# Optimization experiments

Hardware: AMD Instinct MI355X
Metric: run time of the kernel (lower is better)

## Reference

```python
import jax, jax.numpy as jnp
from jax import lax

D_MODEL = 2048
BATCH = 4
SEQ = 4096
DEPTH = 2

GRID_W = 64
CTX_LEN = 256
N_MIXERS = 2
N_RWKV_LAYERS = (DEPTH + N_MIXERS - 1) // N_MIXERS
N_MLA_LAYERS = DEPTH // N_MIXERS
RMS_EPS = 1e-6
RWKV_HEAD = 64
RWKV_HEADS = D_MODEL // RWKV_HEAD
DECAY_LORA = 96
ICLR_LORA = 96
GATE_LORA = 256
GN_EPS = 64e-5
MLA_HEADS = 16
Q_LORA = 512
KV_LORA = 512
QK_NOPE = 128
QK_ROPE = 64
V_HEAD = 128
MLA_SCALE = (QK_NOPE + QK_ROPE) ** -0.5
ROPE_THETA = 10000.0
ROPE_PAIRS_PER_AXIS = QK_ROPE // 4
Q_BLOCK = 128
D_FF = 5632
CONV_W = 3


def rmsnorm(x, g):
    xf = x.astype(jnp.float32)
    y = xf * lax.rsqrt(jnp.mean(xf * xf, axis=-1, keepdims=True) + RMS_EPS)
    return y.astype(x.dtype) * g


def modulate(h, shift, scale):
    return h * (1.0 + scale) + shift


def shift_prev_next(h):
    z = jnp.zeros_like(h[:, :1])
    prev = jnp.concatenate([z, h[:, :-1]], axis=1)
    nxt = jnp.concatenate([h[:, 1:], z], axis=1)
    return prev, nxt


def l2_normalize(t):
    tf = t.astype(jnp.float32)
    n = jnp.sqrt(jnp.sum(tf * tf, axis=-1, keepdims=True))
    return (tf / jnp.maximum(n, 1e-12)).astype(t.dtype)


def rwkv_project(h, mu, wr, wk, wv, w0, w1, w2, a0, a1, a2, g1, g2, k_k, k_a):
    B, L, _ = h.shape
    heads = lambda t: t.reshape(B, L, RWKV_HEADS, RWKV_HEAD)
    prev, nxt = shift_prev_next(h)
    xx = 0.5 * (prev + nxt) - h
    xr, xw, xk, xv, xa, xg = (h + xx * mu[j] for j in range(6))
    r = heads(xr @ wr)
    k = xk @ wk
    v = heads(xv @ wv)
    g = jax.nn.sigmoid(xg @ g1) @ g2
    kk = l2_normalize(heads(k * k_k))
    dirs = []
    for d in range(2):
        w_log = -jax.nn.softplus(-(w0[d] + jnp.tanh(xw @ w1[d]) @ w2[d])) - 0.5
        decay = jnp.exp(-jnp.exp(w_log.astype(jnp.float32)))
        a = jax.nn.sigmoid(a0[d] + (xa @ a1[d]) @ a2[d])
        kd = heads(k * (1.0 + (a - 1.0) * k_a))
        dirs.append((heads(decay), kd, kk * heads(a)))
    return r, v, g, kk, dirs


def rwkv7_scan(S0, r, w, k, v, a, b, reverse):
    xs = tuple(jnp.moveaxis(t.astype(jnp.float32), 1, 0) for t in (r, w, k, v, a, b))

    def step(S, inp):
        rt, wt, kt, vt, at, bt = inp
        sa = jnp.einsum('bhvk,bhk->bhv', S, at)
        S = S * wt[:, :, None, :] + sa[..., :, None] * bt[:, :, None, :] + vt[..., :, None] * kt[:, :, None, :]
        return S, jnp.einsum('bhvk,bhk->bhv', S, rt)

    S, ys = lax.scan(step, S0, xs, reverse=reverse)
    return S, jnp.moveaxis(ys, 0, 1)


def rwkv_readout(y, r, ks, v, g, r_k, gn_w, gn_b, wo):
    B, L, H, N = r.shape
    mean = jnp.mean(y, axis=-1, keepdims=True)
    var = jnp.mean((y - mean) ** 2, axis=-1, keepdims=True)
    yn = ((y - mean) * lax.rsqrt(var + GN_EPS)).astype(r.dtype).reshape(B, L, H * N) * gn_w + gn_b
    bonus = (jnp.sum(r * ks[0] * r_k, axis=-1, keepdims=True)
             + jnp.sum(r * ks[1] * r_k, axis=-1, keepdims=True)) * v
    return ((yn + bonus.reshape(B, L, H * N)) * g) @ wo


def rwkv_mixer(h_ctx, h_lat, need_ctx, mu, wr, wk, wv, wo, w0, w1, w2, a0, a1, a2, g1, g2,
               k_k, k_a, r_k, gn_w, gn_b):
    proj = lambda h: rwkv_project(h, mu, wr, wk, wv, w0, w1, w2, a0, a1, a2, g1, g2, k_k, k_a)
    rc, vc, gc, kkc, dc = proj(h_ctx)
    rl, vl, gl, kkl, dl = proj(h_lat)
    B = h_lat.shape[0]
    S0 = jnp.zeros((B, RWKV_HEADS, RWKV_HEAD, RWKV_HEAD), jnp.float32)
    ys_c, ys_l = [], []
    for d, rev in enumerate((False, True)):
        wc, kc, bc = dc[d]
        wl, kl, bl = dl[d]
        S_ctx, yc = rwkv7_scan(S0, rc, wc, kc, vc, -kkc, bc, rev)
        _, yl = rwkv7_scan(S_ctx, rl, wl, kl, vl, -kkl, bl, rev)
        ys_c.append(yc)
        ys_l.append(yl)
    out_l = rwkv_readout(ys_l[0] + ys_l[1], rl, (dl[0][1], dl[1][1]), vl, gl, r_k, gn_w, gn_b, wo)
    out_c = None
    if need_ctx:
        out_c = rwkv_readout(ys_c[0] + ys_c[1], rc, (dc[0][1], dc[1][1]), vc, gc, r_k, gn_w, gn_b, wo)
    return out_l, out_c


def rope_half(x, cos, sin):
    x1, x2 = jnp.split(x, 2, axis=-1)
    return jnp.concatenate([x1 * cos - x2 * sin, x2 * cos + x1 * sin], axis=-1)


def axial_rope(x, cos_r, sin_r, cos_c, sin_c):
    xr, xc = jnp.split(x, 2, axis=-1)
    return jnp.concatenate([rope_half(xr, cos_r, sin_r), rope_half(xc, cos_c, sin_c)], axis=-1)


def mla_project(h, wdown, qnorm, kvnorm, wuq, wukv, rope):
    B, L, _ = h.shape
    c_q, c_kv, k_rope = jnp.split(h @ wdown, [Q_LORA, Q_LORA + KV_LORA], axis=-1)
    q = (rmsnorm(c_q, qnorm) @ wuq).reshape(B, L, MLA_HEADS, QK_NOPE + QK_ROPE)
    kv = (rmsnorm(c_kv, kvnorm) @ wukv).reshape(B, L, MLA_HEADS, QK_NOPE + V_HEAD)
    q_nope, q_rope = jnp.split(q, [QK_NOPE], axis=-1)
    k_nope, v = jnp.split(kv, [QK_NOPE], axis=-1)
    if rope is not None:
        q_rope = axial_rope(q_rope, *(t[:, None, :] for t in rope))
        k_rope = axial_rope(k_rope, *rope)
    return q_nope, q_rope, k_nope, k_rope, v


def mla_attend(q_nope, q_rope, k_nope, k_rope, v):
    s = (jnp.einsum('bqhd,bkhd->bhqk', q_nope, k_nope)
         + jnp.einsum('bqhr,bkr->bhqk', q_rope, k_rope))
    p = jax.nn.softmax(s.astype(jnp.float32) * MLA_SCALE, axis=-1).astype(v.dtype)
    return jnp.einsum('bhqk,bkhd->bqhd', p, v)


def mla_mixer(h_ctx, h_lat, need_ctx, rope, wdown, qnorm, kvnorm, wuq, wukv, wo):
    qn_c, qr_c, kn_c, kr_c, v_c = mla_project(h_ctx, wdown, qnorm, kvnorm, wuq, wukv, None)
    qn_l, qr_l, kn_l, kr_l, v_l = mla_project(h_lat, wdown, qnorm, kvnorm, wuq, wukv, rope)
    kn = jnp.concatenate([kn_c, kn_l], axis=1)
    kr = jnp.concatenate([kr_c, kr_l], axis=1)
    v = jnp.concatenate([v_c, v_l], axis=1)
    B, L = h_lat.shape[0], h_lat.shape[1]
    nb = L // Q_BLOCK
    to_blocks = lambda t: jnp.moveaxis(t.reshape(B, nb, Q_BLOCK, *t.shape[2:]), 1, 0)
    o = lax.map(lambda qb: mla_attend(qb[0], qb[1], kn, kr, v), (to_blocks(qn_l), to_blocks(qr_l)))
    o = jnp.moveaxis(o, 0, 1).reshape(B, L, MLA_HEADS * V_HEAD)
    out_l = o @ wo
    out_c = None
    if need_ctx:
        oc = mla_attend(qn_c, qr_c, kn_c, kr_c, v_c)
        out_c = oc.reshape(B, h_ctx.shape[1], MLA_HEADS * V_HEAD) @ wo
    return out_l, out_c


def conv_ffn(h, wup, conv_w, conv_b, wdown):
    gate, val = jnp.split(h @ wup, 2, axis=-1)
    prev, nxt = shift_prev_next(gate)
    gate = prev * conv_w[0] + gate * conv_w[1] + nxt * conv_w[2] + conv_b
    return (jax.nn.silu(gate) * val) @ wdown


def setup_inputs(seed: int = 0) -> dict:
    key = jax.random.key(seed)
    ks = iter(jax.random.split(key, 48))
    f32 = jnp.float32
    D, H, N, NA, NB = D_MODEL, RWKV_HEADS, RWKV_HEAD, N_RWKV_LAYERS, N_MLA_LAYERS

    def nrm(shape, scale):
        return jax.random.normal(next(ks), shape, f32) * scale

    def gain(shape):
        return 1.0 + nrm(shape, 0.02)

    decay_base = -6.0 + 5.0 * jnp.linspace(0.0, 1.0, D, dtype=f32) ** 1.5
    return {
        "x": nrm((BATCH, SEQ, D), 1.0),
        "c": nrm((BATCH, D), 1.0),
        "ctx": nrm((BATCH, CTX_LEN, D), 1.0),
        "c_ctx": nrm((D,), 1.0),
        "ada_w": nrm((DEPTH, D, 6 * D), 0.5 * D ** -0.5),
        "ada_b": nrm((DEPTH, 6 * D), 0.02),
        "norm_g": gain((DEPTH, 2, D)),
        "final_g": gain((D,)),
        "rk_mu": jax.random.uniform(next(ks), (NA, 6, D), f32),
        "rk_wr": nrm((NA, D, D), D ** -0.5),
        "rk_wk": nrm((NA, D, D), D ** -0.5),
        "rk_wv": nrm((NA, D, D), D ** -0.5),
        "rk_wo": nrm((NA, D, D), D ** -0.5),
        "rk_w0": decay_base + nrm((NA, 2, D), 0.1),
        "rk_w1": nrm((NA, 2, D, DECAY_LORA), D ** -0.5),
        "rk_w2": nrm((NA, 2, DECAY_LORA, D), 0.1 * DECAY_LORA ** -0.5),
        "rk_a0": nrm((NA, 2, D), 0.1),
        "rk_a1": nrm((NA, 2, D, ICLR_LORA), D ** -0.5),
        "rk_a2": nrm((NA, 2, ICLR_LORA, D), 0.1 * ICLR_LORA ** -0.5),
        "rk_g1": nrm((NA, D, GATE_LORA), D ** -0.5),
        "rk_g2": nrm((NA, GATE_LORA, D), GATE_LORA ** -0.5),
        "rk_kk": 0.85 + nrm((NA, D), 0.02),
        "rk_ka": gain((NA, D)),
        "rk_rk": nrm((NA, H, N), 0.1),
        "rk_gn_w": gain((NA, D)),
        "rk_gn_b": nrm((NA, D), 0.02),
        "ml_wdown": nrm((NB, D, Q_LORA + KV_LORA + QK_ROPE), D ** -0.5),
        "ml_qnorm": gain((NB, Q_LORA)),
        "ml_kvnorm": gain((NB, KV_LORA)),
        "ml_wuq": nrm((NB, Q_LORA, MLA_HEADS * (QK_NOPE + QK_ROPE)), Q_LORA ** -0.5),
        "ml_wukv": nrm((NB, KV_LORA, MLA_HEADS * (QK_NOPE + V_HEAD)), KV_LORA ** -0.5),
        "ml_wo": nrm((NB, MLA_HEADS * V_HEAD, D), (MLA_HEADS * V_HEAD) ** -0.5),
        "ff_wup": nrm((DEPTH, D, 2 * D_FF), D ** -0.5),
        "ff_conv": nrm((DEPTH, CONV_W, D_FF), 0.5),
        "ff_convb": nrm((DEPTH, D_FF), 0.02),
        "ff_wdown": nrm((DEPTH, D_FF, D), D_FF ** -0.5),
    }


def reference(x, c, ctx, c_ctx, ada_w, ada_b, norm_g, final_g,
              rk_mu, rk_wr, rk_wk, rk_wv, rk_wo, rk_w0, rk_w1, rk_w2, rk_a0, rk_a1, rk_a2,
              rk_g1, rk_g2, rk_kk, rk_ka, rk_rk, rk_gn_w, rk_gn_b,
              ml_wdown, ml_qnorm, ml_kvnorm, ml_wuq, ml_wukv, ml_wo,
              ff_wup, ff_conv, ff_convb, ff_wdown):
    n_lat = x.shape[1]
    rows = n_lat // GRID_W
    row = jnp.broadcast_to(jnp.arange(rows)[:, None], (rows, GRID_W)).reshape(-1)
    col = jnp.broadcast_to(jnp.arange(GRID_W)[None, :], (rows, GRID_W)).reshape(-1)
    inv_freq = jnp.float32(ROPE_THETA) ** (-jnp.arange(ROPE_PAIRS_PER_AXIS, dtype=jnp.float32) / ROPE_PAIRS_PER_AXIS)
    ang_r = row.astype(jnp.float32)[:, None] * inv_freq
    ang_c = col.astype(jnp.float32)[:, None] * inv_freq
    rope = (jnp.cos(ang_r).astype(x.dtype), jnp.sin(ang_r).astype(x.dtype),
            jnp.cos(ang_c).astype(x.dtype), jnp.sin(ang_c).astype(x.dtype))

    s_ctx = ctx
    for i in range(DEPTH):
        last = i == DEPTH - 1
        m_lat = jax.nn.silu(c) @ ada_w[i] + ada_b[i]
        m_ctx = jax.nn.silu(c_ctx) @ ada_w[i] + ada_b[i]
        sh1, sc1, gt1, sh2, sc2, gt2 = (t[:, None, :] for t in jnp.split(m_lat, 6, axis=-1))
        csh1, csc1, cgt1, csh2, csc2, cgt2 = jnp.split(m_ctx, 6, axis=-1)
# ... rest of the reference not shown
```

## Files before the change

kernel.hip:

```cpp
#include <hip/hip_runtime.h>
#include <hip/hip_cooperative_groups.h>
#include <cstdio>
#include <cstdint>
namespace cg = cooperative_groups;

#define LAS __attribute__((address_space(3)))
typedef unsigned short bf16_t;
typedef short bf16x8 __attribute__((ext_vector_type(8)));
typedef short s16x4 __attribute__((ext_vector_type(4)));
typedef float f32x4 __attribute__((ext_vector_type(4)));
typedef float f32x2 __attribute__((ext_vector_type(2)));
typedef float f32x16 __attribute__((ext_vector_type(16)));
typedef unsigned u32x4 __attribute__((ext_vector_type(4)));
typedef unsigned u32x2 __attribute__((ext_vector_type(2)));

constexpr int D = 2048, NL = 16384, NC = 1024, T = NL + NC, SEQ = 4096, CTXL = 256, DFF = 5632, MODW = 12288;
constexpr size_t MiB = 1u << 20;
constexpr size_t WS_MOD = 0;
constexpr size_t WS_BAR = 512 * 1024;
constexpr size_t WS_XC = 1 * MiB;
constexpr size_t WS_W = 9 * MiB;
constexpr size_t WS_BIG = 115 * MiB;
constexpr size_t WS_KV = 523 * MiB;
constexpr size_t WS_GF = WS_BIG + 32 * MiB;
// ... 67 lines not shown
    if (E.mode == 4) {
        bf16_t* Gf = (bf16_t*)E.o0; bf16_t* RAW = (bf16_t*)E.o1; bf16_t* VAL = (bf16_t*)E.o2;
        const int ch0 = u.pn * HALF + wc * 32 + 8 * fq;
        f32x4 cw0[2], cw1[2], cw2[2], cbb[2];
#pragma unroll
        for (int n = 0; n < 2; ++n) { cw0[n] = *(const f32x4*)(E.b0 + ch0 + 4 * n); cw1[n] = *(const f32x4*)(E.b0 + DFF + ch0 + 4 * n); cw2[n] = *(const f32x4*)(E.b0 + 2 * DFF + ch0 + 4 * n); cbb[n] = *(const f32x4*)(E.b1 + ch0 + 4 * n); }
#pragma unroll
        for (int ai = 0; ai < 2; ++ai) {
            const int rowb = u.pm * BM + ai * HALF + wr * 64, blk = rowb >> 6;
#pragma unroll
            for (int m = 0; m < 4; ++m) {
                float o[8];
#pragma unroll
                for (int n = 0; n < 2; ++n) {
                    const f32x4 c0 = cw0[n], c1 = cw1[n], c2 = cw2[n], cbv = cbb[n];
#pragma unroll
                    for (int e = 0; e < 4; ++e) {
                        const float gc = acc[ai][0][m][n][e];
                        const float gp = m > 0 ? acc[ai][0][m > 0 ? m - 1 : 0][n][e] : dpp_mov<0x121>(acc[ai][0][3][n][e]);
                        const float gn = m < 3 ? acc[ai][0][m < 3 ? m + 1 : 3][n][e] : dpp_mov<0x12F>(acc[ai][0][0][n][e]);
                        const float gt = gp * c0[e] + gc * c1[e] + gn * c2[e] + cbv[e];
                        o[4 * n + e] = gt * __builtin_amdgcn_rcpf(1.0f + __expf(-gt)) * acc[ai][1][m][n][e];
                    }
                }
                u32x4 w; w.x = cvt_pk_bf16(o[0], o[1]); w.y = cvt_pk_bf16(o[2], o[3]); w.z = cvt_pk_bf16(o[4], o[5]); w.w = cvt_pk_bf16(o[6], o[7]);
                *(u32x4*)(Gf + (size_t)(rowb + 4 * fr + m) * DFF + ch0) = w;
                {
                    const int br = 4 * fr + m;
                    const int slot = br == 0 ? 0 : br == 1 ? 1 : br == 62 ? 2 : br == 63 ? 3 : -1;
                    if (slot >= 0) {
                        u32x4 g; g.x = cvt_pk_bf16(acc[ai][0][m][0][0], acc[ai][0][m][0][1]); g.y = cvt_pk_bf16(acc[ai][0][m][0][2], acc[ai][0][m][0][3]);
                        g.z = cvt_pk_bf16(acc[ai][0][m][1][0], acc[ai][0][m][1][1]); g.w = cvt_pk_bf16(acc[ai][0][m][1][2], acc[ai][0][m][1][3]);
                        *(u32x4*)(RAW + ((size_t)blk * 4 + slot) * DFF + ch0) = g;
                        if (slot == 0 || slot == 3) {
                            u32x4 vv; vv.x = cvt_pk_bf16(acc[ai][1][m][0][0], acc[ai][1][m][0][1]); vv.y = cvt_pk_bf16(acc[ai][1][m][0][2], acc[ai][1][m][0][3]);
                            vv.z = cvt_pk_bf16(acc[ai][1][m][1][0], acc[ai][1][m][1][1]); vv.w = cvt_pk_bf16(acc[ai][1][m][1][2], acc[ai][1][m][1][3]);
                            *(u32x4*)(VAL + ((size_t)blk * 2 + (slot ? 1 : 0)) * DFF + ch0) = vv;
                        }
                    }
                }
                asm volatile("" ::: "memory");
            }
        }
        return;
    }
    if (E.mode <= 1) {
        unsigned short* base = (u.z == 1 && E.o1) ? (unsigned short*)E.o1 : (u.z == 2 && E.o2) ? (unsigned short*)E.o2 : (unsigned short*)E.o0 + (size_t)u.z * E.sCz;
        const int row0 = u.pm * BM + wr * 64 + fr, col0 = u.pn * BM + wc * 32 + 8 * fq;
        const int act = E.mode == 0 ? ((E.acts >> (4 * u.z)) & 15) : 0;
        f32x4 bv[2][2];
#pragma unroll
        for (int bj = 0; bj < 2; ++bj)
#pragma unroll
            for (int n = 0; n < 2; ++n) bv[bj][n] = (f32x4){0.f, 0.f, 0.f, 0.f};
        if (E.mode == 1) {
            const int zz = u.z + E.acts;
            const float* bp = (zz < 2 ? E.b0 + zz * D : E.b1 + (zz - 2) * D) + col0;
#pragma unroll
            for (int bj = 0; bj < 2; ++bj)
#pragma unroll
                for (int n = 0; n < 2; ++n) bv[bj][n] = *(const f32x4*)(bp + bj * HALF + 4 * n);
        }
#pragma unroll
        for (int ai = 0; ai < 2; ++ai)
#pragma unroll
            for (int m = 0; m < 4; ++m) {
                unsigned short* rowp = base + (size_t)(row0 + ai * HALF + m * 16) * E.ldc + col0;
#pragma unroll
                for (int bj = 0; bj < 2; ++bj) {
                    f32x4 v0 = acc[ai][bj][m][0] + bv[bj][0], v1 = acc[ai][bj][m][1] + bv[bj][1];
                    u32x4 w;
                    if (E.mode == 0) {
                        if (act == 1) {
#pragma unroll
                            for (int e = 0; e < 4; ++e) { v0[e] = tanhf_(v0[e]); v1[e] = tanhf_(v1[e]); }
                        } else if (act == 2) {
#pragma unroll
                            for (int e = 0; e < 4; ++e) { v0[e] = sigmoidf_(v0[e]); v1[e] = sigmoidf_(v1[e]); }
                        }
                        w.x = cvt_pk_bf16(v0[0], v0[1]); w.y = cvt_pk_bf16(v0[2], v0[3]); w.z = cvt_pk_bf16(v1[0], v1[1]); w.w = cvt_pk_bf16(v1[2], v1[3]);
                    } else {
                        const float sc = (u.z + E.acts < 2) ? 0.6065306597126334f : 1.0f;
#pragma unroll
                        for (int e = 0; e < 4; ++e) { v0[e] = sc * sigmoidf_(v0[e]); v1[e] = sc * sigmoidf_(v1[e]); }
                        w.x = cvt_pk_f16(v0[0], v0[1]); w.y = cvt_pk_f16(v0[2], v0[3]); w.z = cvt_pk_f16(v1[0], v1[1]); w.w = cvt_pk_f16(v1[2], v1[3]);
                    }
                    *(u32x4*)(rowp + bj * HALF) = w;
                }
                asm volatile("" ::: "memory");
            }
    } else {
        const int col0 = u.pn * BM + wc * 32 + 4 * fq;
        const int rowt = u.pm * BM;
        if (E.mode == 2) {
            float* base = (float*)E.o0;
#pragma unroll
            for (int ai = 0; ai < 2; ++ai)
#pragma unroll
                for (int m = 0; m < 4; ++m) {
                    float* rowp = base + (size_t)(rowt + ai * HALF + wr * 64 + m * 16 + fr) * E.ldc + col0;
#pragma unroll
                    for (int bj = 0; bj < 2; ++bj)
#pragma unroll
                        for (int n = 0; n < 2; ++n) *(f32x4*)(rowp + bj * HALF + n * 16) = acc[ai][bj][m][n];
                    asm volatile("" ::: "memory");
                }
        } else {
            const bool lat = rowt < NL;
            const int v = lat ? (rowt >> 12) : 4;
            const float* xin = lat ? E.xin_l + (size_t)rowt * D : E.xin_c + (size_t)(rowt - NL) * D;
            float* xout = lat ? E.xout_l + (size_t)rowt * D : E.xout_c + (size_t)(rowt - NL) * D;
            const float* gp = E.gate + (size_t)v * MODW + col0;
            f32x4 gv[2][2];
#pragma unroll
            for (int bj = 0; bj < 2; ++bj)
#pragma unroll
                for (int n = 0; n < 2; ++n) gv[bj][n] = *(const f32x4*)(gp + bj * HALF + n * 16);
#pragma unroll
            for (int ai = 0; ai < 2; ++ai)
#pragma unroll
                for (int mp = 0; mp < 4; mp += 2) {
                    f32x4 xi[2][2][2];
#pragma unroll
                    for (int m = 0; m < 2; ++m) {
                        const size_t off = (size_t)(ai * HALF + wr * 64 + (mp + m) * 16 + fr) * D + col0;
#pragma unroll
                        for (int bj = 0; bj < 2; ++bj)
#pragma unroll
                            for (int n = 0; n < 2; ++n) xi[m][bj][n] = *(const f32x4*)(xin + off + bj * HALF + n * 16);
                    }
                    asm volatile("" ::: "memory");
#pragma unroll
                    for (int m = 0; m < 2; ++m) {
                        const size_t off = (size_t)(ai * HALF + wr * 64 + (mp + m) * 16 + fr) * D + col0;
#pragma unroll
                        for (int bj = 0; bj < 2; ++bj)
#pragma unroll
                            for (int n = 0; n < 2; ++n) *(f32x4*)(xout + off + bj * HALF + n * 16) = xi[m][bj][n] + gv[bj][n] * acc[ai][bj][mp + m][n];
                    }
                    asm volatile("" ::: "memory");
                }
        }
    }
}

struct EpiSrc { int ph, gi; };
__device__ __forceinline__ void make_epi(const EpiSrc& es, Epi& E);
__device__ __forceinline__ void gemm_phase(LAS unsigned char* lds, const Gemm g, const StaticOrder& S, const EpiSrc es, const int perm, const int tid) {
    const int wid = __builtin_amdgcn_readfirstlane(tid >> 6), lane = tid & 63, wr = wid >> 2, wc = wid & 3, fr = lane & 15, fq = lane >> 4;
    const int K = g.K, nt = K / BK;
    unsigned voffA, voffB;
    { int R, C; stage_rc(tid * 16, R, C); const int Rb = (perm & 1) ? ((R & ~31) + perm32(R & 31)) : R;
        const int Ra = (perm & 2) ? ((R & ~63) + 4 * (R & 15) + ((R >> 4) & 3)) : R;
        voffA = (unsigned)(Ra * g.lda + C) * 2u; voffB = (unsigned)(Rb * g.ldb + C) * 2u; }
    const unsigned kstep = BK * 2;
    const unsigned hstepA = (unsigned)HALF * g.lda * 2, hstepB = (unsigned)HALF * g.ldb * 2;
    const unsigned tstepA = 2 * hstepA, tstepB = 2 * hstepB;
    const unsigned r64voffA = hstepA >> 1, r64voffB = hstepB >> 1; const unsigned voffA_ = voffA, voffB_ = voffB;
    const unsigned ldsw = (unsigned)wid * 1024u;
    const int aoff = lds_byte(wr * 64 + fr, fq * 8), boff = lds_byte(wc * 32 + fr, fq * 8);
#define PG8_SA(b, h) (((b) * 2 + (h)) * HTB)
#define PG8_SB(b, h) ((4 + (b) * 2 + (h)) * HTB)
#define PG8_STAGE(bufoff, gbase, voff) do { _Pragma("unroll") for (int _i = 0; _i < 2; ++_i) \
        __builtin_amdgcn_global_load_lds((const unsigned*)((const char*)(gbase) + _i * r64##voff + voff##_), (LAS unsigned*)(lds + (bufoff) + ldsw + _i * 8192), 16, 0, 0); } while (0)
#define PG8_LDA(dst, b, h) do { _Pragma("unroll") for (int m = 0; m < 4; ++m) _Pragma("unroll") for (int k = 0; k < 2; ++k) dst[m][k] = *(const LAS bf16x8*)(lds + PG8_SA(b, h) + aoff + m * 2048 + k * 1024); } while (0)
#define PG8_LDB(dst, b, h) do { _Pragma("unroll") for (int n = 0; n < 2; ++n) _Pragma("unroll") for (int k = 0; k < 2; ++k) dst[n][k] = *(const LAS bf16x8*)(lds + PG8_SB(b, h) + boff + n * 2048 + k * 1024); } while (0)
#define PG8_MMA(ai, bj, At, Bt) do { __builtin_amdgcn_s_setprio(1); _Pragma("unroll") for (int m = 0; m < 4; ++m) _Pragma("unroll") for (int n = 0; n < 2; ++n) _Pragma("unroll") for (int k = 0; k < 2; ++k) \
// ... 248 lines not shown
#pragma unroll
                for (int e = 0; e < 8; ++e) sy += y[e];
                const float mean = red8(sy) * (1.0f / 64.0f);
                float sq = 0.f;
#pragma unroll
                for (int e = 0; e < 8; ++e) { const float dd = y[e] - mean; sq += dd * dd; }
                const float rstd = rsqrtf(red8(sq) * (1.0f / 64.0f) + 64e-5f);
                const float bonus = bon[u];
                float o[8];
#pragma unroll
                for (int e = 0; e < 8; ++e) o[e] = ((y[e] - mean) * rstd * gwc[e] + gbc[e] + bonus * v8[e]) * g8[e];
                u32x4 w; w.x = cvt_pk_bf16(o[0], o[1]); w.y = cvt_pk_bf16(o[2], o[3]); w.z = cvt_pk_bf16(o[4], o[5]); w.w = cvt_pk_bf16(o[6], o[7]);
                *(u32x4*)(Y2 + off) = w;
            }
        }
    }
}

__device__ __forceinline__ void conv_phase(const bf16_t* U, bf16_t* Gf, const float* cw, const float* cb, int nrows, int gtid, int ngt) {
    const long nitems = (long)(nrows / 8) * (DFF / 8);
    for (long it = gtid; it < nitems; it += ngt) {
        const int r0 = (int)(it / (DFF / 8)) * 8, c = (int)(it % (DFF / 8)) * 8;
        const bool lat = r0 < NL; const int t0 = lat ? (r0 & 4095) : ((r0 - NL) & 255), L = lat ? SEQ : CTXL;
        const bf16_t* up = U + (size_t)r0 * (2 * DFF) + c;
        u32x4 gt[10], vl[8];
        gt[0] = (u32x4){0, 0, 0, 0}; gt[9] = (u32x4){0, 0, 0, 0};
        if (t0 > 0) gt[0] = *(const u32x4*)(up - 2 * DFF);
        if (t0 + 8 < L) gt[9] = *(const u32x4*)(up + 8 * (2 * DFF));
#pragma unroll
        for (int i = 0; i < 8; ++i) { gt[i + 1] = *(const u32x4*)(up + (size_t)i * (2 * DFF)); vl[i] = *(const u32x4*)(up + (size_t)i * (2 * DFF) + DFF); }
        float w0[8], w1[8], w2[8], bb[8];
        { const f32x4 a = *(const f32x4*)(cw + c), b = *(const f32x4*)(cw + c + 4); w0[0] = a.x; w0[1] = a.y; w0[2] = a.z; w0[3] = a.w; w0[4] = b.x; w0[5] = b.y; w0[6] = b.z; w0[7] = b.w; }
        { const f32x4 a = *(const f32x4*)(cw + DFF + c), b = *(const f32x4*)(cw + DFF + c + 4); w1[0] = a.x; w1[1] = a.y; w1[2] = a.z; w1[3] = a.w; w1[4] = b.x; w1[5] = b.y; w1[6] = b.z; w1[7] = b.w; }
        { const f32x4 a = *(const f32x4*)(cw + 2 * DFF + c), b = *(const f32x4*)(cw + 2 * DFF + c + 4); w2[0] = a.x; w2[1] = a.y; w2[2] = a.z; w2[3] = a.w; w2[4] = b.x; w2[5] = b.y; w2[6] = b.z; w2[7] = b.w; }
        { const f32x4 a = *(const f32x4*)(cb + c), b = *(const f32x4*)(cb + c + 4); bb[0] = a.x; bb[1] = a.y; bb[2] = a.z; bb[3] = a.w; bb[4] = b.x; bb[5] = b.y; bb[6] = b.z; bb[7] = b.w; }
#pragma unroll
        for (int i = 0; i < 8; ++i) {
            float o[8];
#pragma unroll
            for (int e = 0; e < 4; ++e) {
                const float p0 = bf_lo(gt[i][e]), p1 = bf_hi(gt[i][e]), q0 = bf_lo(gt[i + 1][e]), q1 = bf_hi(gt[i + 1][e]), n0 = bf_lo(gt[i + 2][e]), n1 = bf_hi(gt[i + 2][e]);
                const float g0 = p0 * w0[2 * e] + q0 * w1[2 * e] + n0 * w2[2 * e] + bb[2 * e], g1 = p1 * w0[2 * e + 1] + q1 * w1[2 * e + 1] + n1 * w2[2 * e + 1] + bb[2 * e + 1];
                o[2 * e] = g0 * __builtin_amdgcn_rcpf(1.0f + __expf(-g0)) * bf_lo(vl[i][e]); o[2 * e + 1] = g1 * __builtin_amdgcn_rcpf(1.0f + __expf(-g1)) * bf_hi(vl[i][e]);
            }
            u32x4 w; w.x = cvt_pk_bf16(o[0], o[1]); w.y = cvt_pk_bf16(o[2], o[3]); w.z = cvt_pk_bf16(o[4], o[5]); w.w = cvt_pk_bf16(o[6], o[7]);
            *(u32x4*)(Gf + (size_t)(r0 + i) * DFF + c) = w;
        }
    }
}

__device__ __forceinline__ void fixup_phase(const bf16_t* RAW, const bf16_t* VAL, bf16_t* Gf, const float* cw, const float* cb, int nrows, int gtid, int ngt) {
    const int nitems = (nrows / 64) * 2 * (DFF / 8);
    for (int it = gtid; it < nitems; it += ngt) {
        const int c = (it % (DFF / 8)) * 8, be = it / (DFF / 8), edge = be & 1, blk = be >> 1;
        const int r = blk * 64 + (edge ? 63 : 0);
        const bool lat = r < NL; const int t = lat ? (r & 4095) : ((r - NL) & 255), L = lat ? SEQ : CTXL;
        u32x4 gp = {0, 0, 0, 0}, gn = {0, 0, 0, 0}, gc, vl;
        if (edge == 0) {
            if (t > 0) gp = *(const u32x4*)(RAW + ((size_t)(blk - 1) * 4 + 3) * DFF + c);
            gc = *(const u32x4*)(RAW + ((size_t)blk * 4 + 0) * DFF + c); gn = *(const u32x4*)(RAW + ((size_t)blk * 4 + 1) * DFF + c);
            vl = *(const u32x4*)(VAL + ((size_t)blk * 2 + 0) * DFF + c);
        } else {
            gp = *(const u32x4*)(RAW + ((size_t)blk * 4 + 2) * DFF + c); gc = *(const u32x4*)(RAW + ((size_t)blk * 4 + 3) * DFF + c);
            if (t < L - 1) gn = *(const u32x4*)(RAW + ((size_t)(blk + 1) * 4 + 0) * DFF + c);
            vl = *(const u32x4*)(VAL + ((size_t)blk * 2 + 1) * DFF + c);
        }
        float o[8];
#pragma unroll
        for (int e = 0; e < 4; ++e) {
#pragma unroll
            for (int hh = 0; hh < 2; ++hh) {
                const int ch = c + 2 * e + hh;
                const float p = hh ? bf_hi(gp[e]) : bf_lo(gp[e]), q = hh ? bf_hi(gc[e]) : bf_lo(gc[e]), n = hh ? bf_hi(gn[e]) : bf_lo(gn[e]), vv = hh ? bf_hi(vl[e]) : bf_lo(vl[e]);
                const float gt = p * cw[ch] + q * cw[DFF + ch] + n * cw[2 * DFF + ch] + cb[ch];
                o[2 * e + hh] = gt * __builtin_amdgcn_rcpf(1.0f + __expf(-gt)) * vv;
            }
        }
        u32x4 w; w.x = cvt_pk_bf16(o[0], o[1]); w.y = cvt_pk_bf16(o[2], o[3]); w.z = cvt_pk_bf16(o[4], o[5]); w.w = cvt_pk_bf16(o[6], o[7]);
        *(u32x4*)(Gf + (size_t)r * DFF + c) = w;
    }
}

__device__ __forceinline__ void mla_mid_phase(const KP& P, int gw, int ngw, int lane) {
    const bf16_t* CQ = (const bf16_t*)(P.ws() + WS_BIG + S68);
    bf16_t* CQn = (bf16_t*)(P.ws() + WS_BIG + 153 * MiB); bf16_t* CKVn = (bf16_t*)(P.ws() + WS_BIG + 170 * MiB); bf16_t* KR = (bf16_t*)(P.ws() + WS_BIG + 187 * MiB);
    const float* qn = P.in(27); const float* kvn = P.in(28);
    for (int r = gw; r < T; r += ngw) {
        const bf16_t* row = CQ + (size_t)r * 1280;
        u32x4 raw[2];
#pragma unroll
        for (int part = 0; part < 2; ++part) raw[part] = *(const u32x4*)(row + part * 512 + lane * 8);
        float ssv[2]; f32x4 av[2], bv[2];
#pragma unroll
        for (int part = 0; part < 2; ++part) {
            av[part] = (f32x4){bf_lo(raw[part].x), bf_hi(raw[part].x), bf_lo(raw[part].y), bf_hi(raw[part].y)};
            bv[part] = (f32x4){bf_lo(raw[part].z), bf_hi(raw[part].z), bf_lo(raw[part].w), bf_hi(raw[part].w)};
            const f32x4 a = av[part], b = bv[part];
            ssv[part] = (a.x * a.x + a.y * a.y) + (a.z * a.z + a.w * a.w) + (b.x * b.x + b.y * b.y) + (b.z * b.z + b.w * b.w);
        }
#pragma unroll
        for (int o = 1; o < 64; o <<= 1) { ssv[0] += __shfl_xor(ssv[0], o); ssv[1] += __shfl_xor(ssv[1], o); }
#pragma unroll
        for (int part = 0; part < 2; ++part) {
            const float rs = rsqrtf(ssv[part] * (1.0f / 512.0f) + 1e-6f);
            const float* gp = (part ? kvn : qn) + lane * 8;
            const f32x4 g0 = *(const f32x4*)gp, g1 = *(const f32x4*)(gp + 4);
            const f32x4 o0 = av[part] * rs * g0, o1 = bv[part] * rs * g1;
            u32x4 w; w.x = cvt_pk_bf16(o0.x, o0.y); w.y = cvt_pk_bf16(o0.z, o0.w); w.z = cvt_pk_bf16(o1.x, o1.y); w.w = cvt_pk_bf16(o1.z, o1.w);
            *(u32x4*)((part ? CKVn : CQn) + (size_t)r * 512 + lane * 8) = w;
        }
        if (lane < 32) {
            const int hf = lane >> 4, i = lane & 15;
            const float x1 = __uint_as_float((unsigned)row[1024 + hf * 32 + i] << 16), x2 = __uint_as_float((unsigned)row[1024 + hf * 32 + 16 + i] << 16);
            float o1 = x1, o2 = x2;
            if (r < NL) {
                const int t = r & 4095; const float pos = (float)(hf ? (t & 63) : (t >> 6));
                const float ang = pos * exp2f(-(float)i * (13.287712379549449f / 16.0f));
                const float cs = __cosf(ang), sn = __sinf(ang);
                o1 = x1 * cs - x2 * sn; o2 = x2 * cs + x1 * sn;
            }
            KR[(size_t)r * 64 + hf * 32 + i] = (bf16_t)(cvt_pk_bf16(o1, o1) & 0xffffu);
            KR[(size_t)r * 64 + hf * 32 + 16 + i] = (bf16_t)(cvt_pk_bf16(o2, o2) & 0xffffu);
        }
    }
}

__device__ __forceinline__ int scan_row(int chunk, int tk, int d, int b) {
    const int s = chunk * 32 + tk;
    if (chunk < 8) return NL + b * CTXL + (d ? (CTXL - 1 - s) : s);
    const int s2 = s - CTXL; return b * SEQ + (d ? (SEQ - 1 - s2) : s2);
}
__device__ __forceinline__ void scan_phase(const KP& P, LAS unsigned char* lds, const int tid, const int bx, const int G) {
    LAS float* buf = (LAS float*)lds;
    LAS float* ybuf = (LAS float*)(lds + 98304);
    const bf16_t* R = (const bf16_t*)P.out(); const bf16_t* Kb = (const bf16_t*)(P.ws() + WS_KV); const bf16_t* Vb = (const bf16_t*)(P.ws() + WS_KV + S68);
    const unsigned short* EA = (const unsigned short*)(P.ws() + WS_BIG);
    constexpr int NCH = (CTXL + SEQ) / 32;
    for (int u = bx; u < 256; u += G) {
        const int d = u & 1, h = (u >> 1) & 31, b = u >> 6;
        const unsigned short* Ed = EA + (size_t)d * T * D; const unsigned short* Ad = EA + (size_t)(2 + d) * T * D;
        unsigned short* Yd = (unsigned short*)(P.ws() + WS_BIG) + (size_t)(4 + d) * T * D;
        const int tk = tid >> 4, cg = tid & 15, ch = h * 64 + cg * 4;
        const f32x4 kkc = *(const f32x4*)(P.in(21) + ch), kac = *(const f32x4*)(P.in(22) + ch), rkc = *(const f32x4*)(P.in(23) + ch);
        float* BONd = (float*)(P.ws() + WS_BON) + (size_t)d * T * 32;
        const int v = tid >> 3, kc = tid & 7;
        f32x2 S[4];
#pragma unroll
        for (int i = 0; i < 4; ++i) S[i] = (f32x2){0.f, 0.f};
        u32x2 lr, lk, lv, le, la;
#define SC_LOAD(c) do { const size_t off_ = (size_t)scan_row((c), tk, d, b) * D + ch; lr = *(const u32x2*)(R + off_); lk = *(const u32x2*)(Kb + off_); lv = *(const u32x2*)(Vb + off_); \
            le = *(const u32x2*)(Ed + off_); la = *(const u32x2*)(Ad + off_); } while (0)
#define SC_WRITE(bi, cc) do { const f32x4 k4 = {bf_lo(lk.x), bf_hi(lk.x), bf_lo(lk.y), bf_hi(lk.y)}; const f32x4 kx = k4 * kkc; \
            const f32x4 a4 = {h_lo(la.x), h_hi(la.x), h_lo(la.y), h_hi(la.y)}; const f32x4 e4 = {h_lo(le.x), h_hi(le.x), h_lo(le.y), h_hi(le.y)}; \
            const f32x4 kd = k4 * ((a4 - 1.0f) * kac + 1.0f); \
            const f32x4 rq_ = (f32x4){bf_lo(lr.x), bf_hi(lr.x), bf_lo(lr.y), bf_hi(lr.y)} * kd * rkc; \
            float ss_ = (kx.x * kx.x + kx.y * kx.y) + (kx.z * kx.z + kx.w * kx.w), bo_ = (rq_.x + rq_.y) + (rq_.z + rq_.w); \
            ss_ = red16(ss_); bo_ = red16(bo_);        \
            if (cg == 0) BONd[(size_t)scan_row((cc), tk, d, b) * 32 + h] = bo_;        \
            const float inv_ = rsqrtf(fmaxf(ss_, 1e-24f)); const f32x4 kkv = kx * inv_;        \
            const f32x4 bb = kkv * a4; \
            const f32x4 ww = {__expf(-e4.x), __expf(-e4.y), __expf(-e4.z), __expf(-e4.w)}; \
            LAS float* bp_ = buf + (bi) * 12288 + tk * 384 + cg * 4; \
            *(LAS f32x4*)(bp_) = ww; *(LAS f32x4*)(bp_ + 64) = kd; *(LAS f32x4*)(bp_ + 128) = -kkv; *(LAS f32x4*)(bp_ + 192) = bb; \
            *(LAS f32x4*)(bp_ + 256) = (f32x4){bf_lo(lr.x), bf_hi(lr.x), bf_lo(lr.y), bf_hi(lr.y)}; *(LAS f32x4*)(bp_ + 320) = (f32x4){bf_lo(lv.x), bf_hi(lv.x), bf_lo(lv.y), bf_hi(lv.y)}; } while (0)
        __syncthreads();
        SC_LOAD(0); SC_WRITE(0, 0);
        __syncthreads();
#pragma unroll 1
        for (int c = 0; c < NCH; ++c) {
            if (c + 1 < NCH) SC_LOAD(c + 1);
            const LAS float* cb = buf + (c & 1) * 12288 + kc * 8;
#pragma unroll 4
            for (int s = 0; s < 32; ++s) {
                const LAS float* p = cb + s * 384;
                const f32x4 w0 = *(const LAS f32x4*)(p), w1 = *(const LAS f32x4*)(p + 4);
                const f32x4 k0 = *(const LAS f32x4*)(p + 64), k1 = *(const LAS f32x4*)(p + 68);
                const f32x4 a0 = *(const LAS f32x4*)(p + 128), a1 = *(const LAS f32x4*)(p + 132);
                const f32x4 b0 = *(const LAS f32x4*)(p + 192), b1 = *(const LAS f32x4*)(p + 196);
                const f32x4 r0 = *(const LAS f32x4*)(p + 256), r1 = *(const LAS f32x4*)(p + 260);
                const float vv = buf[(c & 1) * 12288 + s * 384 + 320 + v];
                f32x2 sa2 = S[0] * (f32x2){a0.x, a0.y};
                sa2 += S[1] * (f32x2){a0.z, a0.w}; sa2 += S[2] * (f32x2){a1.x, a1.y}; sa2 += S[3] * (f32x2){a1.z, a1.w};
                const float sa = red8(sa2.x + sa2.y);
                const f32x2 sav = {sa, sa}, vv2 = {vv, vv};
                S[0] = S[0] * (f32x2){w0.x, w0.y} + sav * (f32x2){b0.x, b0.y} + vv2 * (f32x2){k0.x, k0.y};
                S[1] = S[1] * (f32x2){w0.z, w0.w} + sav * (f32x2){b0.z, b0.w} + vv2 * (f32x2){k0.z, k0.w};
                S[2] = S[2] * (f32x2){w1.x, w1.y} + sav * (f32x2){b1.x, b1.y} + vv2 * (f32x2){k1.x, k1.y};
                S[3] = S[3] * (f32x2){w1.z, w1.w} + sav * (f32x2){b1.z, b1.w} + vv2 * (f32x2){k1.z, k1.w};
                f32x2 y2 = S[0] * (f32x2){r0.x, r0.y};
                y2 += S[1] * (f32x2){r0.z, r0.w}; y2 += S[2] * (f32x2){r1.x, r1.y}; y2 += S[3] * (f32x2){r1.z, r1.w};
                const float y = red8(y2.x + y2.y);
                if (kc == 0) ybuf[s * 64 + v] = y;
            }
            __syncthreads();
            {
                const f32x4 y4 = *(const LAS f32x4*)(ybuf + tk * 64 + cg * 4);
// ... 175 lines not shown
#define XB_SPIN(cond, bar) do { unsigned _sp = 0; while (cond) { __builtin_amdgcn_s_sleep(1); \
    if ((++_sp & 255u) == 0u) { if (xb_ld(&(bar)[XB_TMO])) break; if (_sp > XB_SPIN_CAP) { atomicAdd(&(bar)[XB_TMO], 1u); break; } } } } while (0)
struct XcdBarrier { unsigned* bar; unsigned x; volatile LAS unsigned* st; };
__device__ __forceinline__ void xcd_barrier_complete(unsigned* bar, unsigned x, unsigned& nloc, unsigned& nx) {
    const unsigned G = gridDim.x * gridDim.y * gridDim.z;
    unsigned sum, cnt, mine, sp = 0u;
    for (;;) {
        sum = 0u; cnt = 0u; mine = 0u;
#pragma unroll
        for (unsigned j = 0; j < 16; ++j) { const unsigned c = xb_ld(&bar[XB_XCNT(j)]); sum += c; cnt += (c > 0u) ? 1u : 0u; mine = (j == x) ? c : mine; }
        if (sum == G) break;
        __builtin_amdgcn_s_sleep(1);
        if ((++sp & 255u) == 0u) { if (xb_ld(&bar[XB_TMO])) break; if (sp > XB_SPIN_CAP) { atomicAdd(&bar[XB_TMO], 1u); break; } }
    }
    nloc = mine > 0u ? mine : 1u; nx = cnt > 0u ? cnt : 1u;
}
__device__ __forceinline__ void xcd_barrier(const XcdBarrier& b) {
    asm volatile("s_waitcnt vmcnt(0)" ::: "memory");
    __syncthreads();
    if (threadIdx.x == 0) {
        unsigned* bar = b.bar;
        __builtin_amdgcn_s_waitcnt(0);
        unsigned nloc = b.st[0], nx = b.st[1];
        if (nloc == 0u) { xcd_barrier_complete(bar, b.x, nloc, nx); b.st[0] = nloc; b.st[1] = nx; }
        const unsigned old = xb_add(&bar[XB_XSUB(b.x)], 1u);
        const unsigned gen = old / nloc;
        if (old + 1u == (gen + 1u) * nloc) {
            __builtin_amdgcn_fence(__ATOMIC_RELEASE, "agent");
            asm volatile("s_waitcnt vmcnt(0)" ::: "memory");
            const unsigned og = xb_add(&bar[XB_TOP], 1u);
            const unsigned tg = og / nx;
            if (og + 1u == (tg + 1u) * nx) xb_add(&bar[XB_TOPGEN], 1u);
            else XB_SPIN(xb_ld(&bar[XB_TOPGEN]) == tg, bar);
            __builtin_amdgcn_fence(__ATOMIC_ACQUIRE, "agent");
            xb_add(&bar[XB_XGEN(b.x)], 1u);
            asm volatile("s_waitcnt vmcnt(0)" ::: "memory");
        } else {
            XB_SPIN(xb_ld(&bar[XB_XGEN(b.x)]) == gen, bar);
            __builtin_amdgcn_fence(__ATOMIC_ACQUIRE, "agent");
            asm volatile("s_waitcnt vmcnt(0)" ::: "memory");
        }
    }
    __syncthreads();
}

__device__ __forceinline__ void setup_gemm(const KP& P, int ph, int gi, pg8::Gemm& g, pg8::Epi& e) {
    unsigned char* ws = P.ws(); const bf16_t* W = (const bf16_t*)(ws + WS_W); bf16_t* BIG = (bf16_t*)(ws + WS_BIG);
    const float* MOD = (const float*)(ws + WS_MOD);
    e.mode = 0; e.perm = 1; e.acts = 0; e.o0 = nullptr; e.o1 = nullptr; e.o2 = nullptr; e.sCz = 0; e.ldc = D; e.b0 = nullptr; e.b1 = nullptr;
    g.sAz = 0; g.sBz = 0; g.nz = 1; g.M = T;
    const size_t TD = (size_t)T * D;
    switch (ph) {
    case 2:
        if (gi == 0) {
            g.A = BIG; g.lda = D; g.sAz = (int)TD; g.Bt = W + W_RKV / 2; g.ldb = D; g.sBz = D * D; g.N = D; g.K = D; g.nz = 3;
            e.o0 = P.out(); e.o1 = ws + WS_KV; e.o2 = ws + WS_KV + S68; e.ldc = D;
        } else {
            g.A = BIG + 3 * TD; g.lda = D; g.sAz = (int)TD; g.Bt = W + W_L1 / 2; g.ldb = D; g.sBz = 256 * D; g.N = 256; g.K = D; g.nz = 3;
            e.o0 = (unsigned char*)P.out() + S68; e.sCz = (long)T * 256; e.ldc = 256; e.acts = 1 | (0 << 4) | (2 << 8);
        }
        break;
    case 3:
        g.A = (const bf16_t*)((unsigned char*)P.out() + S68) + (size_t)gi * T * 256; g.lda = 256; g.sAz = 64; g.Bt = W + W_L2 / 2 + (size_t)gi * 2 * D * 256; g.ldb = 256; g.sBz = D * 256 + 64; g.N = D; g.K = 128; g.nz = 2;
        e.mode = 1; e.acts = 2 * gi; e.o0 = BIG + (size_t)gi * 2 * TD; e.sCz = (long)TD; e.ldc = D; e.b0 = P.in(13); e.b1 = P.in(16);
        break;
    case 5:
        g.A = (const bf16_t*)((unsigned char*)P.out() + S68) + 2 * (size_t)T * 256; g.lda = 256; g.Bt = W + W_G2 / 2; g.ldb = 256; g.N = D; g.K = 256;
        e.o0 = BIG; e.ldc = D;
        break;
    case 7:
        g.A = BIG + TD; g.lda = D; g.Bt = W + W_RWO / 2; g.ldb = D; g.N = D; g.K = D;
        e.mode = 3; e.perm = 0; e.xin_l = P.in(0); e.xin_c = P.in(2); e.xout_l = P.out(); e.xout_c = (float*)(ws + WS_XC); e.gate = MOD + 4096;
        break;
    case 9:
        g.A = (const bf16_t*)(ws + WS_KV); g.lda = D; g.Bt = W + W_UP / 2; g.ldb = D; g.N = 2 * DFF; g.K = D;
        e.mode = 4; e.o0 = ws + WS_GF; e.o1 = ws + WS_BIG; e.o2 = ws + WS_BIG + 16 * MiB; e.b0 = P.in(33); e.b1 = P.in(34);
        break;
    case 11:
        g.A = (const bf16_t*)(ws + WS_GF); g.lda = DFF; g.Bt = W + W_DN / 2; g.ldb = DFF; g.N = D; g.K = DFF;
        e.mode = 3; e.perm = 0; e.xin_l = P.out(); e.xin_c = (const float*)(ws + WS_XC); e.xout_l = P.out(); e.xout_c = (float*)(ws + WS_XC); e.gate = MOD + 10240;
        break;
    case 13:
        g.A = BIG; g.lda = D; g.Bt = W + W_MLD / 2; g.ldb = D; g.N = 1280; g.K = D;
        e.mode = 0; e.perm = 1; e.o0 = ws + WS_BIG + S68; e.ldc = 1280;
        break;
    case 15:
        if (gi == 0) {
            g.A = (const bf16_t*)(ws + WS_BIG + 153 * MiB); g.lda = 512; g.Bt = W + W_UQ / 2; g.ldb = 512; g.M = NL; g.N = 3072; g.K = 512;
            e.o0 = ws + WS_BIG + 190 * MiB; e.ldc = 3072;
        } else {
            g.A = (const bf16_t*)(ws + WS_BIG + 170 * MiB); g.lda = 512; g.Bt = W + W_UKV / 2; g.ldb = 512; g.N = 4096; g.K = 512;
            e.o0 = ws + WS_KV; e.ldc = 4096;
        }
        break;
    case 17:
        g.A = BIG; g.lda = D; g.Bt = W + W_MLO / 2; g.ldb = D; g.M = NL; g.N = D; g.K = D;
        e.mode = 3; e.perm = 0; e.xin_l = P.out(); e.xin_c = (const float*)(ws + WS_XC); e.xout_l = P.out(); e.xout_c = (float*)(ws + WS_XC); e.gate = MOD + 5 * MODW + 4096;
        break;
    case 19:
        g.A = (const bf16_t*)(ws + WS_KV); g.lda = D; g.Bt = W + W_UP / 2; g.ldb = D; g.M = NL; g.N = 2 * DFF; g.K = D;
        e.mode = 4; e.o0 = ws + WS_GF; e.o1 = ws + WS_BIG; e.o2 = ws + WS_BIG + 16 * MiB; e.b0 = P.in(33) + 3 * DFF; e.b1 = P.in(34) + DFF;
        break;
    default:
        g.A = (const bf16_t*)(ws + WS_GF); g.lda = DFF; g.Bt = W + W_DN / 2; g.ldb = DFF; g.M = NL; g.N = D; g.K = DFF;
        e.mode = 3; e.perm = 0; e.xin_l = P.out(); e.xin_c = (const float*)(ws + WS_XC); e.xout_l = P.out(); e.xout_c = (float*)(ws + WS_XC); e.gate = MOD + 5 * MODW + 10240;
        break;
    }
}

namespace pg8 { __device__ __forceinline__ void make_epi(const EpiSrc& es, Epi& E) { const KP P = kargs(); Gemm g; setup_gemm(P, es.ph, es.gi, g, E); } }
__global__ void __launch_bounds__(512) fwd_megakernel(Params Punused) {
    extern __shared__ __attribute__((aligned(16))) unsigned char lds_raw[];
    cg::grid_group grid = cg::this_grid();
    LAS unsigned char* lds = (LAS unsigned char*)lds_raw;
    volatile LAS unsigned* bst = (volatile LAS unsigned*)(lds + 131072 + 64);
    if (threadIdx.x < 2) bst[threadIdx.x] = 0u;
    __syncthreads();
    if (blockIdx.x == 0) { const KP P0 = kargs(); unsigned* bw = (unsigned*)(P0.ws() + WS_BAR); for (int i = threadIdx.x; i < XCD_BAR_WORDS; i += 512) __hip_atomic_store(bw + i, 0u, __ATOMIC_RELAXED, __HIP_MEMORY_SCOPE_AGENT); }
#ifndef EN_MASK
#define EN_MASK 0xffffffffu
#endif
#define EN(k) (((EN_MASK) >> (k)) & 1u)
#ifndef DUP_MASK
#define DUP_MASK 0u
#endif
#ifndef XSYNC
#define XSYNC 0
#endif
#pragma unroll 1
    for (int ph2 = 0; ph2 < 46; ++ph2) {
        const int ph = ph2 >> 1;
        if ((ph2 & 1) && !(((unsigned)(DUP_MASK) >> ph) & 1u)) continue;
        int tid = threadIdx.x; asm volatile("" : "+v"(tid));
        int bx = blockIdx.x, G = gridDim.x; asm volatile("" : "+s"(bx), "+s"(G));
#define lane (tid & 63)
#define wave (__builtin_amdgcn_readfirstlane(tid >> 6))
#define gw (bx * 8 + wave)
#define ngw (G * 8)
#define gtid (bx * 512 + tid)
#define ngt (G * 512)
        const KP P = kargs();
        unsigned char* ws = P.ws();
        bf16_t* W = (bf16_t*)(ws + WS_W);
        const float* MOD = (const float*)(ws + WS_MOD);
        switch (ph) {
        case 0: if (EN(0)) {
            adaln_tasks(P, lds, tid, bx, G);
            __syncthreads();
            LAS float* scr = (LAS float*)(lds + wave * 16384);
            constexpr int NIT = 4 * 2048 + 4 * 96 + 256 + 256 + 11264 + 5632;
            for (int it = gw; it < NIT; it += ngw) {
                int r = it;
                TR(P.in(9), D, D, W + W_RKV / 2, D, 0)
                TR(P.in(10), D, D, W + W_RKV / 2 + (size_t)D * D, D, 0)
                TR(P.in(11), D, D, W + W_RKV / 2 + 2 * (size_t)D * D, D, 0)
                TR(P.in(12), D, D, W + W_RWO / 2, D, 0)
                TR(P.in(14), D, 96, W + W_L1 / 2, D, 0)
                TR(P.in(14) + D * 96, D, 96, W + W_L1 / 2, D, 96)
                TR(P.in(17), D, 96, W + W_L1 / 2 + 256 * D, D, 0)
                TR(P.in(17) + D * 96, D, 96, W + W_L1 / 2 + 256 * D, D, 96)
                TR(P.in(19), D, 256, W + W_L1 / 2 + 2 * 256 * D, D, 0)
                TR(P.in(20), 256, D, W + W_G2 / 2, 256, 0)
                TRI(P.in(32), D, 2 * DFF, W + W_UP / 2, D)
                TR(P.in(35), DFF, D, W + W_DN / 2, DFF, 0)
            }
            for (int idx = gtid; idx < 4 * D * 256; idx += ngt) {
                const int z = idx >> 19, n = (idx >> 8) & 2047, kk = idx & 255, d = z & 1;
                const float* src = z < 2 ? P.in(15) : P.in(18);
                float val = 0.f; if (kk >= 96 * d && kk < 96 * d + 96) val = src[((size_t)d * 96 + (kk - 96 * d)) * D + n];
                W[W_L2 / 2 + idx] = (bf16_t)(cvt_pk_bf16(val, val) & 0xffffu);
            }
            for (int idx = gtid; idx < 2 * 64 * D; idx += ngt) { const int z = idx / (64 * D), rem = idx % (64 * D); W[W_L1 / 2 + (size_t)z * 256 * D + 192 * D + rem] = 0; }
        } break;
        case 1: if (EN(1)) mix_phase(P, gw, ngw, lane); break;
        case 4: if (EN(4)) scan_phase(P, lds, tid, bx, G); break;
        case 6: if (EN(6)) readout_phase(P, gw, ngw, lane); break;
        case 8: if (EN(8)) modnorm_phase(P.out(), (const float*)(ws + WS_XC), P.in(6) + D, MOD, 6144, 8192, (bf16_t*)(ws + WS_KV), T, gw, ngw, lane); break;
        case 10: if (EN(10)) fixup_phase((const bf16_t*)(ws + WS_BIG), (const bf16_t*)(ws + WS_BIG + 16 * MiB), (bf16_t*)(ws + WS_GF), P.in(33), P.in(34), T, gtid, ngt); break;
        case 12: if (EN(12)) {
            modnorm_phase(P.out(), (const float*)(ws + WS_XC), P.in(6) + 2 * D, MOD + 5 * MODW, 0, 2048, (bf16_t*)(ws + WS_BIG), T, gw, ngw, lane);
            LAS float* scr = (LAS float*)(lds + wave * 16384);
            constexpr int NIT = 32 * 34 + 8 * 96 + 8 * 128 + 2048 + 11264 + 5632;
            for (int it = gw; it < NIT; it += ngw) {
                int r = it;
                TR(P.in(26), D, 1088, W + W_MLD / 2, D, 0)
                TR(P.in(29), 512, 3072, W + W_UQ / 2, 512, 0)
                TR(P.in(30), 512, 4096, W + W_UKV / 2, 512, 0)
                TR(P.in(31), D, D, W + W_MLO / 2, D, 0)
                TRI(P.in(32) + (size_t)D * 2 * DFF, D, 2 * DFF, W + W_UP / 2, D)
                TR(P.in(35) + (size_t)DFF * D, DFF, D, W + W_DN / 2, DFF, 0)
            }
            for (int idx = gtid; idx < 192 * D; idx += ngt) W[W_MLD / 2 + (size_t)1088 * D + idx] = 0;
        } break;
        case 14: if (EN(14)) mla_mid_phase(P, gw, ngw, lane); break;
        case 16: if (EN(16)) {
            const int vcu = (G % 8 == 0) ? (bx % 8) * (G / 8) + bx / 8 : bx;
            for (int u = vcu; u < 1024; u += G) {
                const int bh = u >> 4, qb = u & 15;
                att::attn_unit((const bf16_t*)(ws + WS_BIG + 190 * MiB), (const bf16_t*)(ws + WS_KV), (const bf16_t*)(ws + WS_BIG + 187 * MiB), (bf16_t*)(ws + WS_BIG), bh >> 4, bh & 15, qb, (char*)lds_raw, tid);
            }
        } break;
        case 18: if (EN(18)) modnorm_phase(P.out(), (const float*)(ws + WS_XC), P.in(6) + 3 * D, MOD + 5 * MODW, 6144, 8192, (bf16_t*)(ws + WS_KV), NL, gw, ngw, lane); break;
        case 20: if (EN(20)) fixup_phase((const bf16_t*)(ws + WS_BIG), (const bf16_t*)(ws + WS_BIG + 16 * MiB), (bf16_t*)(ws + WS_GF), P.in(33) + 3 * DFF, P.in(34) + DFF, NL, gtid, ngt); break;
        case 22: if (EN(22)) {
            const float* fg = P.in(7);
            for (int r0 = 4 * gw; r0 < NL; r0 += 4 * ngw) {
                float* xr = P.out() + (size_t)r0 * D;
                f32x4 x[4][8]; float ss[4];
#pragma unroll
                for (int i = 0; i < 4; ++i) {
                    float sq = 0.f;
#pragma unroll
                    for (int j = 0; j < 8; ++j) { x[i][j] = *(const f32x4*)(xr + (size_t)i * D + 4 * lane + 256 * j); sq += (x[i][j].x * x[i][j].x + x[i][j].y * x[i][j].y) + (x[i][j].z * x[i][j].z + x[i][j].w * x[i][j].w); }
                    ss[i] = sq;
                }
#pragma unroll
                for (int o = 1; o < 64; o <<= 1) {
#pragma unroll
                    for (int i = 0; i < 4; ++i) ss[i] += __shfl_xor(ss[i], o);
                }
#pragma unroll
                for (int j = 0; j < 8; ++j) {
                    const int col = 4 * lane + 256 * j; const f32x4 gg = *(const f32x4*)(fg + col);
#pragma unroll
                    for (int i = 0; i < 4; ++i) *(f32x4*)(xr + (size_t)i * D + col) = x[i][j] * rsqrtf(ss[i] * (1.0f / D) + 1e-6f) * gg;
                }
            }
        } break;
        default: if (EN(2)) {
            const int ng = (ph == 2 || ph == 3 || ph == 15) ? 2 : 1;
#pragma unroll 1
            for (int gi = 0; gi < ng; ++gi) {
                pg8::Gemm g; pg8::Epi e; setup_gemm(P, ph, gi, g, e);
                pg8::StaticOrder S; S.init(g.M, g.N, g.nz, G, bx);
                pg8::EpiSrc es; es.ph = ph; es.gi = gi;
                pg8::gemm_phase(lds, g, S, es, e.perm | (e.mode == 4 ? 2 : 0), tid);
            }
        } break;
        }
        if (ph == 0) {
            grid.sync();
            if (threadIdx.x == 0) { const KP P1 = kargs(); (void)xb_add((unsigned*)(P1.ws() + WS_BAR) + XB_XCNT(xb_xcc_id()), 1u); }
        } else { XcdBarrier xb2; { const KP P1 = kargs(); xb2.bar = (unsigned*)(P1.ws() + WS_BAR); } xb2.x = xb_xcc_id(); xb2.st = (volatile LAS unsigned*)(lds + 131072 + 64); xcd_barrier(xb2); }
    }
}

#undef lane
#undef wave
#undef gw
#undef ngw
#undef gtid
#undef ngt
extern "C" void kernel_launch(void* const* d_in, const int* in_sizes, int n_in, void* d_out, int out_size, void* d_ws, size_t ws_size, hipStream_t stream) {
    static int grid = 0;
    if (grid == 0) {
        if (n_in != 36 || out_size != NL * D || ws_size < WS_END) { fprintf(stderr, "kernel_launch: unexpected shapes (n_in %d out %d ws %zu)\n", n_in, out_size, ws_size); grid = -1; return; }
        int dev = 0, cus = 0, per_cu = 0;
        hipGetDevice(&dev);
        hipDeviceGetAttribute(&cus, hipDeviceAttributeMultiprocessorCount, dev);
        hipFuncSetAttribute((const void*)fwd_megakernel, hipFuncAttributeMaxDynamicSharedMemorySize, LDS_BYTES);
        hipOccupancyMaxActiveBlocksPerMultiprocessor(&per_cu, (const void*)fwd_megakernel, 512, LDS_BYTES);
        if (per_cu < 1) per_cu = 1;
        grid = cus * per_cu;
        if (grid > 256) grid = 256;
    }
    if (grid < 0) return;
    Params p{};
    for (int i = 0; i < 36; ++i) p.in[i] = (const float*)d_in[i];
    p.out = (float*)d_out; p.ws = (unsigned char*)d_ws;
    void* args[] = {&p};
    hipError_t e = hipLaunchCooperativeKernel((const void*)fwd_megakernel, dim3(grid), dim3(512), args, LDS_BYTES, stream);
    if (e != hipSuccess) fprintf(stderr, "cooperative launch failed: %s (grid %d)\n", hipGetErrorString(e), grid);
}
```

Measured before the change: 5.908 ms.

## Store MLA down-projection in fp32, inline sigmoid epilogue, rotate tile order

The MLA down-projection GEMM now writes fp32 output in the plain row layout (mode 2, no permutation) instead of bf16. The mid phase then reads fp32 directly and uses a wave_sum helper in place of the bf16 unpacking. The fp16 sigmoid epilogue now computes exp2/rcp inline from the accumulator and bias using a fused multiply-add. The second GEMM of phase 3 starts from a tile offset of 64 blocks, presumably to spread load or cache use across blocks. The fp32 intermediate doubles the traffic for that buffer, which must still fit its workspace slot.

```diff
diff --git a/kernel.hip b/kernel.hip
--- a/kernel.hip
+++ b/kernel.hip
@@ -173,7 +173,10 @@
                     } else {
                         const float sc = (u.z + E.acts < 2) ? 0.6065306597126334f : 1.0f;
 #pragma unroll
-                        for (int e = 0; e < 4; ++e) { v0[e] = sc * sigmoidf_(v0[e]); v1[e] = sc * sigmoidf_(v1[e]); }
+                        for (int e = 0; e < 4; ++e) {
+                            v0[e] = sc * __builtin_amdgcn_rcpf(1.0f + __builtin_amdgcn_exp2f(fmaf(acc[ai][bj][m][0][e], -1.4426950408889634f, -1.4426950408889634f * bv[bj][0][e])));
+                            v1[e] = sc * __builtin_amdgcn_rcpf(1.0f + __builtin_amdgcn_exp2f(fmaf(acc[ai][bj][m][1][e], -1.4426950408889634f, -1.4426950408889634f * bv[bj][1][e])));
+                        }
                         w.x = cvt_pk_f16(v0[0], v0[1]); w.y = cvt_pk_f16(v0[2], v0[3]); w.z = cvt_pk_f16(v1[0], v1[1]); w.w = cvt_pk_f16(v1[2], v1[3]);
                     }
                     *(u32x4*)(rowp + bj * HALF) = w;
@@ -588,36 +591,25 @@
 }
 
 __device__ __forceinline__ void mla_mid_phase(const KP& P, int gw, int ngw, int lane) {
-    const bf16_t* CQ = (const bf16_t*)(P.ws() + WS_BIG + S68);
+    const float* CQ = (const float*)(P.ws() + WS_BIG + S68);
     bf16_t* CQn = (bf16_t*)(P.ws() + WS_BIG + 153 * MiB); bf16_t* CKVn = (bf16_t*)(P.ws() + WS_BIG + 170 * MiB); bf16_t* KR = (bf16_t*)(P.ws() + WS_BIG + 187 * MiB);
     const float* qn = P.in(27); const float* kvn = P.in(28);
     for (int r = gw; r < T; r += ngw) {
-        const bf16_t* row = CQ + (size_t)r * 1280;
-        u32x4 raw[2];
-#pragma unroll
-        for (int part = 0; part < 2; ++part) raw[part] = *(const u32x4*)(row + part * 512 + lane * 8);
-        float ssv[2]; f32x4 av[2], bv[2];
+        const float* row = CQ + (size_t)r * 1280;
 #pragma unroll
         for (int part = 0; part < 2; ++part) {
-            av[part] = (f32x4){bf_lo(raw[part].x), bf_hi(raw[part].x), bf_lo(raw[part].y), bf_hi(raw[part].y)};
-            bv[part] = (f32x4){bf_lo(raw[part].z), bf_hi(raw[part].z), bf_lo(raw[part].w), bf_hi(raw[part].w)};
-            const f32x4 a = av[part], b = bv[part];
-            ssv[part] = (a.x * a.x + a.y * a.y) + (a.z * a.z + a.w * a.w) + (b.x * b.x + b.y * b.y) + (b.z * b.z + b.w * b.w);
-        }
-#pragma unroll
-        for (int o = 1; o < 64; o <<= 1) { ssv[0] += __shfl_xor(ssv[0], o); ssv[1] += __shfl_xor(ssv[1], o); }
-#pragma unroll
-        for (int part = 0; part < 2; ++part) {
-            const float rs = rsqrtf(ssv[part] * (1.0f / 512.0f) + 1e-6f);
+            const f32x4 a = *(const f32x4*)(row + part * 512 + lane * 8), b = *(const f32x4*)(row + part * 512 + lane * 8 + 4);
+            const float ss = wave_sum((a.x * a.x + a.y * a.y) + (a.z * a.z + a.w * a.w) + (b.x * b.x + b.y * b.y) + (b.z * b.z + b.w * b.w));
+            const float rs = rsqrtf(ss * (1.0f / 512.0f) + 1e-6f);
             const float* gp = (part ? kvn : qn) + lane * 8;
             const f32x4 g0 = *(const f32x4*)gp, g1 = *(const f32x4*)(gp + 4);
-            const f32x4 o0 = av[part] * rs * g0, o1 = bv[part] * rs * g1;
+            const f32x4 o0 = a * rs * g0, o1 = b * rs * g1;
             u32x4 w; w.x = cvt_pk_bf16(o0.x, o0.y); w.y = cvt_pk_bf16(o0.z, o0.w); w.z = cvt_pk_bf16(o1.x, o1.y); w.w = cvt_pk_bf16(o1.z, o1.w);
             *(u32x4*)((part ? CKVn : CQn) + (size_t)r * 512 + lane * 8) = w;
         }
         if (lane < 32) {
             const int hf = lane >> 4, i = lane & 15;
-            const float x1 = __uint_as_float((unsigned)row[1024 + hf * 32 + i] << 16), x2 = __uint_as_float((unsigned)row[1024 + hf * 32 + 16 + i] << 16);
+            const float x1 = row[1024 + hf * 32 + i], x2 = row[1024 + hf * 32 + 16 + i];
             float o1 = x1, o2 = x2;
             if (r < NL) {
                 const int t = r & 4095; const float pos = (float)(hf ? (t & 63) : (t >> 6));
@@ -959,7 +951,7 @@
         break;
     case 13:
         g.A = BIG; g.lda = D; g.Bt = W + W_MLD / 2; g.ldb = D; g.N = 1280; g.K = D;
-        e.mode = 0; e.perm = 1; e.o0 = ws + WS_BIG + S68; e.ldc = 1280;
+        e.mode = 2; e.perm = 0; e.o0 = ws + WS_BIG + S68; e.ldc = 1280;
         break;
     case 15:
         if (gi == 0) {
@@ -1109,7 +1101,7 @@
 #pragma unroll 1
             for (int gi = 0; gi < ng; ++gi) {
                 pg8::Gemm g; pg8::Epi e; setup_gemm(P, ph, gi, g, e);
-                pg8::StaticOrder S; S.init(g.M, g.N, g.nz, G, bx);
+                pg8::StaticOrder S; S.init(g.M, g.N, g.nz, G, (ph == 3 && gi == 1) ? (bx + 64) % G : bx);
                 pg8::EpiSrc es; es.ph = ph; es.gi = gi;
                 pg8::gemm_phase(lds, g, S, es, e.perm | (e.mode == 4 ? 2 : 0), tid);
             }
```

Measured after the change: 5.906 ms. About the same (-0.0%).
